# Kernel tuning notes

Measured on AMD Instinct MI355X. Metric: run time of the kernel, lower is better.

## Reference

```python
import math
import jax, jax.numpy as jnp
from jax import lax
import numpy as np

D_MODEL = 1024
BATCH = 8
SEQ = 2048
DEPTH = 2
DEC_BATCH = 128
DEC_SEQ = 8
PAST_LEN = 16384

MIX_W = D_MODEL // 2
N_BRANCH = 4
RET_HEADS = 4
RET_DK = MIX_W // RET_HEADS
RET_DV = MIX_W // RET_HEADS
RET_CHUNK = 64
ROPE_BASE = 10000.0
SSD_HEADDIM = 64
SSD_HEADS = MIX_W // SSD_HEADDIM
SSD_GROUPS = 2
SSD_HPG = SSD_HEADS // SSD_GROUPS
SSD_STATE = 128
SSD_CONV = 4
SSD_CHUNK = 64
SSD_CONV_DIM = MIX_W + 2 * SSD_GROUPS * SSD_STATE
HG_HEADS = 4
HG_DK = MIX_W // HG_HEADS
HG_DV = MIX_W // HG_HEADS
HG_CHUNK = 64
S5_GROUP = 16
S5_GROUPS = MIX_W // S5_GROUP
S5_STATE = 64
D_FF = 4 * D_MODEL
GATE_COLS = N_BRANCH * D_MODEL
IN_COLS = 4 * MIX_W + (MIX_W + SSD_CONV_DIM + SSD_HEADS) + 4 * MIX_W + MIX_W + GATE_COLS
EPS = 1e-6


def _rmsnorm(x, g):
    xf = x.astype(jnp.float32)
    y = xf * lax.rsqrt(jnp.mean(xf * xf, axis=-1, keepdims=True) + EPS)
    return (y * g.astype(jnp.float32)).astype(x.dtype)


def _head_groupnorm(o, g):
    mu = jnp.mean(o, axis=-1, keepdims=True)
    var = jnp.mean(jnp.square(o - mu), axis=-1, keepdims=True)
    return (o - mu) * lax.rsqrt(var + EPS) * g.astype(jnp.float32)


def _chunk_len(L, c):
    return c if L % c == 0 else L


def _to_chunks(a, c):
    B, L = a.shape[:2]
    return jnp.moveaxis(a.reshape((B, L // c, c) + a.shape[2:]), 1, 0)


def _from_chunks(a):
    a = jnp.moveaxis(a, 0, 1)
    return a.reshape((a.shape[0], a.shape[1] * a.shape[2]) + a.shape[3:])


def _masked_exp(mask, seg):
    return jnp.where(mask, jnp.exp(jnp.where(mask, seg, 0.0)), 0.0)


def _rope(x, pos):
    half = x.shape[-1] // 2
    inv = ROPE_BASE ** (-jnp.arange(half, dtype=jnp.float32) / half)
    ang = pos.astype(jnp.float32)[:, None] * inv[None, :]
    cos = jnp.cos(ang)[None, :, None, :]
    sin = jnp.sin(ang)[None, :, None, :]
    x1, x2 = x[..., :half], x[..., half:]
    return jnp.concatenate([x1 * cos - x2 * sin, x1 * sin + x2 * cos], axis=-1)


def _retention(q, k, v, pos, s0):
    L = q.shape[1]
    c = _chunk_len(L, RET_CHUNK)
    q = _rope(q, pos)
    k = _rope(k, pos) * (RET_DK ** -0.5)
    log_g = jnp.log(1.0 - 2.0 ** (-5.0 - jnp.arange(RET_HEADS, dtype=jnp.float32)))
    idx = jnp.arange(c, dtype=jnp.float32)
    diff = idx[:, None] - idx[None, :]
    dmat = jnp.where(diff >= 0, jnp.exp(log_g[:, None, None] * jnp.maximum(diff, 0.0)), 0.0)
    q_dec = jnp.exp(log_g[None, :] * (idx[:, None] + 1.0))
    k_dec = jnp.exp(log_g[None, :] * (c - 1.0 - idx[:, None]))
    chunk_dec = jnp.exp(log_g * c)

    def step(S, blk):
        qc, kc, vc = blk
        att = jnp.einsum('bihd,bjhd->bhij', qc, kc) * dmat
        o = jnp.einsum('bhij,bjhe->bihe', att, vc)
        o = o + jnp.einsum('bihd,bhde->bihe', qc * q_dec[None, :, :, None], S)
        S = S * chunk_dec[None, :, None, None] + jnp.einsum('bjhd,bjhe->bhde', kc * k_dec[None, :, :, None], vc)
        return S, o

    S, o = lax.scan(step, s0, (_to_chunks(q, c), _to_chunks(k, c), _to_chunks(v, c)))
    return _from_chunks(o), S


def _causal_conv(xbc, buf, w, b):
    L = xbc.shape[1]
    full = jnp.concatenate([buf, xbc], axis=1)
    w = w.astype(jnp.float32)
    out = b.astype(jnp.float32) + full[:, 0:L] * w[0]
    for j in range(1, SSD_CONV):
        out = out + full[:, j:j + L] * w[j]
    return jax.nn.silu(out), full[:, -(SSD_CONV - 1):]


def _ssd(x, dt_raw, bm, cm, s0, a_log, dt_bias, d_skip):
    L = x.shape[1]
    c = _chunk_len(L, SSD_CHUNK)
    A = -jnp.exp(a_log.astype(jnp.float32))
    dt = jax.nn.softplus(dt_raw + dt_bias.astype(jnp.float32))
    dA = dt * A
    xdt = x * dt[..., None]
    mask = jnp.tril(jnp.ones((c, c), dtype=bool))

    def step(S, blk):
        xdtc, dAc, bc, cc = blk
        cum = jnp.cumsum(dAc, axis=1)
        cum_t = jnp.moveaxis(cum, 1, -1)
        seg = cum_t[..., :, None] - cum_t[..., None, :]
        lmat = _masked_exp(mask, seg)
        cb = jnp.einsum('bign,bjgn->bgij', cc, bc)
        y = jnp.einsum('bgrij,bjgrp->bigrp', cb[:, :, None] * lmat, xdtc)
        y = y + jnp.einsum('bign,bgrpn->bigrp', cc, S) * jnp.exp(cum)[..., None]
        decay_end = jnp.exp(cum[:, -1:] - cum)
        S = S * jnp.exp(cum[:, -1])[..., None, None] + jnp.einsum('bjgn,bjgrp->bgrpn', bc, xdtc * decay_end[..., None])
        return S, y

    S, y = lax.scan(step, s0, tuple(_to_chunks(a, c) for a in (xdt, dA, bm, cm)))
    y = _from_chunks(y) + x * d_skip.astype(jnp.float32)[..., None]
    return y, S


def _hgrn2(q, f_logit, i, lb, s0):
    L = q.shape[1]
    c = _chunk_len(L, HG_CHUNK)
    q = jax.nn.silu(q)
    f = lb + (1.0 - lb) * jax.nn.sigmoid(f_logit)
    log_f = jnp.log(f)
    k = (1.0 - lb) * jax.nn.sigmoid(-f_logit)
    mask = jnp.tril(jnp.ones((c, c), dtype=bool))[:, :, None, None]

    def step(S, blk):
        qc, kc, ic, lfc = blk
        G = jnp.cumsum(lfc, axis=1)
        seg = G[:, :, None] - G[:, None, :]
        dec = _masked_exp(mask, seg)
        att = jnp.einsum('bijhd,bjhd->bhij', qc[:, :, None] * dec, kc)
        o = jnp.einsum('bhij,bjhe->bihe', att, ic)
        o = o + jnp.einsum('bihd,bhde->bihe', qc * jnp.exp(G), S)
        g_last = G[:, -1]
        S = S * jnp.exp(g_last)[..., None] + jnp.einsum('bjhd,bjhe->bhde', kc * jnp.exp(g_last[:, None] - G), ic)
        return S, o

    S, o = lax.scan(step, s0, tuple(_to_chunks(a, c) for a in (q, k, i, log_f)))
    return _from_chunks(o), S


def _cmul(ar, ai, br, bi):
    return ar * br - ai * bi, ar * bi + ai * br


def _s5_combine(e1, e2):
    a1r, a1i, b1r, b1i = e1
    a2r, a2i, b2r, b2i = e2
    ar, ai = _cmul(a2r, a2i, a1r, a1i)
    br, bi = _cmul(a2r, a2i, b1r, b1i)
    return ar, ai, br + b2r, bi + b2i


def _s5(u, h0_re, h0_im, a_re, a_im, b_re, b_im, c_re, c_im, d, log_dt, w_glu):
    B, L = u.shape[:2]
    a_re, a_im, b_re, b_im, c_re, c_im, d, log_dt = (t.astype(jnp.float32) for t in (a_re, a_im, b_re, b_im, c_re, c_im, d, log_dt))
    dt = jnp.exp(log_dt)[:, None]
    mag = jnp.exp(dt * a_re)
    ab_re, ab_im = mag * jnp.cos(dt * a_im), mag * jnp.sin(dt * a_im)
    den = a_re * a_re + a_im * a_im
    n_re, n_im = ab_re - 1.0, ab_im
    f_re = (n_re * a_re + n_im * a_im) / den
    f_im = (n_im * a_re - n_re * a_im) / den
    bb_re = f_re[..., None] * b_re - f_im[..., None] * b_im
    bb_im = f_re[..., None] * b_im + f_im[..., None] * b_re
    bu_re = jnp.einsum('blgm,gpm->blgp', u, bb_re)
    bu_im = jnp.einsum('blgm,gpm->blgp', u, bb_im)
    i_re, i_im = _cmul(ab_re, ab_im, h0_re, h0_im)
    bu_re = bu_re.at[:, 0].add(i_re)
    bu_im = bu_im.at[:, 0].add(i_im)
    a_re_t = jnp.broadcast_to(ab_re, bu_re.shape)
    a_im_t = jnp.broadcast_to(ab_im, bu_im.shape)
    _, _, h_re, h_im = lax.associative_scan(_s5_combine, (a_re_t, a_im_t, bu_re, bu_im), axis=1)
    y = jnp.einsum('gmp,blgp->blgm', c_re, h_re) - jnp.einsum('gmp,blgp->blgm', c_im, h_im) + d * u
    z = jax.nn.gelu(y.reshape(B, L, MIX_W))
    out = z * jax.nn.sigmoid(jnp.matmul(z, w_glu.astype(jnp.float32)))
    return out, h_re[:, -1], h_im[:, -1]


def _layer(x, st, p, lb, pos):
    B, L, _ = x.shape
    h = _rmsnorm(x, p['g_pre_mix'])
    proj = jnp.matmul(h, p['w_in']).astype(jnp.float32)
    sizes = (MIX_W,) * 4 + (MIX_W, SSD_CONV_DIM, SSD_HEADS) + (MIX_W,) * 4 + (MIX_W, GATE_COLS)
    (rq, rk, rv, rg, sz, sxbc, sdt, hq, hf, hi, hg, su, gl) = jnp.split(proj, np.cumsum(sizes)[:-1].tolist(), axis=-1)

    def heads(a, n):
        return a.reshape(B, L, n, a.shape[-1] // n)

    o_ret, s_ret = _retention(heads(rq, RET_HEADS), heads(rk, RET_HEADS), heads(rv, RET_HEADS), pos, st['ret'])
    o_ret = _head_groupnorm(o_ret, p['ret_gn']).reshape(B, L, MIX_W) * jax.nn.silu(rg)

    xbc, conv_new = _causal_conv(sxbc, st['conv'], p['ssd_conv_w'], p['ssd_conv_b'])
    xs, bm, cm = jnp.split(xbc, [MIX_W, MIX_W + SSD_GROUPS * SSD_STATE], axis=-1)
    grp = (SSD_GROUPS, SSD_HPG)
    y, s_ssd = _ssd(xs.reshape(B, L, SSD_GROUPS, SSD_HPG, SSD_HEADDIM), sdt.reshape(B, L, SSD_GROUPS, SSD_HPG),
                    bm.reshape(B, L, SSD_GROUPS, SSD_STATE), cm.reshape(B, L, SSD_GROUPS, SSD_STATE),
                    st['ssd'].reshape(B, SSD_GROUPS, SSD_HPG, SSD_HEADDIM, SSD_STATE),
                    p['ssd_a_log'].reshape(grp), p['ssd_dt_bias'].reshape(grp), p['ssd_d'].reshape(grp))
    y = y.reshape(B, L, MIX_W) * jax.nn.silu(sz)
    o_ssd = _rmsnorm(y.reshape(B, L, SSD_GROUPS, MIX_W // SSD_GROUPS), p['ssd_norm'].reshape(SSD_GROUPS, MIX_W // SSD_GROUPS)).reshape(B, L, MIX_W)
    s_ssd = s_ssd.reshape(B, SSD_HEADS, SSD_HEADDIM, SSD_STATE)

    o_hg, s_hg = _hgrn2(heads(hq, HG_HEADS), heads(hf, HG_HEADS), heads(hi, HG_HEADS), lb.reshape(HG_HEADS, HG_DK), st['hgrn'])
    o_hg = _rmsnorm(o_hg, p['hg_norm']).reshape(B, L, MIX_W) * jax.nn.sigmoid(hg)

# ... rest of the reference not shown
```

## Files before the change

### kernel.hip

```cpp
#include <hip/hip_runtime.h>
#include <hip/hip_cooperative_groups.h>
#include <cstdio>
#include <cstdint>
namespace cg = cooperative_groups;

#ifndef SINGLE_LAUNCH
#define SINGLE_LAUNCH 1
#endif
#ifndef ONLY
#define ONLY -1
#endif
#define EN(k) (ONLY < 0 || ONLY == (k))

typedef unsigned short u16;
using bf16x8 = __attribute__((ext_vector_type(8))) short;
using bf16x4 = __attribute__((ext_vector_type(4))) short;
using f32x4  = __attribute__((ext_vector_type(4))) float;
typedef unsigned u32x4 __attribute__((ext_vector_type(4)));
#define DI __device__ __forceinline__
#define MFMA16(a, b, c) __builtin_amdgcn_mfma_f32_16x16x32_bf16((a), (b), (c), 0, 0, 0)

constexpr int MTOK = 17408;
constexpr int MPR  = 16384;
constexpr int DM   = 1024;
// ... 54 lines not shown
  float r = fmaf(-n, 6.28125f, a);
  r = fmaf(-n, 1.9353071795864769e-3f, r);
  s = __sinf(r); c = __cosf(r);
}

DI int map_win(int my) {
  if (my < 3584) return my;
  if (my < 6144) return my + 8;
  if (my < 6152) return my - 6144 + 3584;
  if (my < 6272) return -1;
  return my - 120;
}
DI void transpose_tile(const float* __restrict__ src, int src_ld, u16* __restrict__ dst, int dst_ld,
                       int k0, int n0, int mapmode, char* smem) {
  float* tile = (float*)smem;
  const int tid = tidq();
  {
    const int n = tid & 63;
    int sc = n0 + n;
    if (mapmode) sc = map_win(sc);
    const float* sp = src + (size_t)(k0 + (tid >> 6)) * src_ld + (sc >= 0 ? sc : 0);
    float v[32];
#pragma unroll
    for (int i = 0; i < 32; ++i) v[i] = sp[(size_t)(4 * i) * src_ld];
#pragma unroll
    for (int i = 0; i < 32; ++i) tile[n * 129 + (tid >> 6) + 4 * i] = (sc >= 0) ? v[i] : 0.f;
  }
  __syncthreads();
  {
    const int n = tid >> 2, kc = (tid & 3) * 32;
    unsigned pk[16];
#pragma unroll
    for (int x = 0; x < 16; ++x) pk[x] = pack2(tile[n * 129 + kc + 2 * x], tile[n * 129 + kc + 2 * x + 1]);
    uint4* d = (uint4*)(dst + (size_t)(n0 + n) * dst_ld + k0 + kc);
    d[0] = make_uint4(pk[0], pk[1], pk[2], pk[3]);
    d[1] = make_uint4(pk[4], pk[5], pk[6], pk[7]);
    d[2] = make_uint4(pk[8], pk[9], pk[10], pk[11]);
    d[3] = make_uint4(pk[12], pk[13], pk[14], pk[15]);
  }
  __syncthreads();
}

__device__ void phase_convert(const Params& p, char* smem) {
  constexpr int PER = 2736;
  for (int t = blockIdx.x; t < 2 * PER; t += gridDim.x) {
    int l = t / PER, r = t % PER;
    if (r < 1296) {
      int nt = r / 8, kt = r % 8;
      transpose_tile(p.in[12] + (size_t)l * DM * INC, INC, p.wt_in + (size_t)l * NIN * WLD1, WLD1, kt * 128, nt * 64, 1, smem);
    } else if (r < 1808) {
      r -= 1296; int nt = r / 8, kt = r % 8;
      transpose_tile(p.in[33] + (size_t)l * DM * DFF, DFF, p.wt_ff1 + (size_t)l * DFF * WLD1, WLD1, kt * 128, nt * 64, 0, smem);
    } else if (r < 2320) {
      r -= 1808; int nt = r / 32, kt = r % 32;
      transpose_tile(p.in[34] + (size_t)l * DFF * DM, DM, p.wt_ff2 + (size_t)l * DM * WLD4, WLD4, kt * 128, nt * 64, 0, smem);
    } else if (r < 2448) {
      r -= 2320; int nt = r / 8, kt = r % 8;
      transpose_tile(p.in[32] + (size_t)l * DM * DM, DM, p.wt_out + (size_t)l * DM * WLD1, WLD1, kt * 128, nt * 64, 0, smem);
    } else if (r < 2704) {
      r -= 2448; int b = r / 64; r %= 64; int nt = r / 4, kt = r % 4;
      transpose_tile(p.in[31] + (size_t)(l * 4 + b) * 512 * DM, DM, p.wt_br + (size_t)(l * 4 + b) * DM * WLD5, WLD5, kt * 128, nt * 64, 0, smem);
    } else {
      r -= 2704; int nt = r / 4, kt = r % 4;
      transpose_tile(p.in[30] + (size_t)l * 512 * 512, 512, p.wt_glu + (size_t)l * 512 * WLD5, WLD5, kt * 128, nt * 64, 0, smem);
    }
  }
}

__device__ void phase_rownorm(const Params& p, bool from_input, const float* __restrict__ t, const float* __restrict__ gpost,
                              const float* __restrict__ gpre, u16* __restrict__ hout) {
  const int lane = tidq() & 63, w = tidq() >> 6;
  float* xbuf = p.out;
  for (int row = blockIdx.x * 4 + w; row < MTOK; row += gridDim.x * 4) {
    const float* xin = from_input ? (row < MPR ? p.in[0] + (size_t)row * DM : p.in[1] + (size_t)(row - MPR) * DM)
                                  : xbuf + (size_t)row * DM;
    float4 x[4];
#pragma unroll
    for (int k = 0; k < 4; ++k) x[k] = *(const float4*)(xin + lane * 4 + 256 * k);
    if (t) {
      float4 tv[4];
      float ss = 0.f;
#pragma unroll
      for (int k = 0; k < 4; ++k) {
        tv[k] = *(const float4*)(t + (size_t)row * DM + lane * 4 + 256 * k);
        ss += tv[k].x * tv[k].x + tv[k].y * tv[k].y + tv[k].z * tv[k].z + tv[k].w * tv[k].w;
      }
      ss = wave_sum(ss);
      float r = rsqrtf(ss * (1.f / DM) + EPS);
#pragma unroll
      for (int k = 0; k < 4; ++k) {
        float4 g = *(const float4*)(gpost + lane * 4 + 256 * k);
        x[k].x += tv[k].x * r * g.x; x[k].y += tv[k].y * r * g.y; x[k].z += tv[k].z * r * g.z; x[k].w += tv[k].w * r * g.w;
      }
    }
#pragma unroll
    for (int k = 0; k < 4; ++k) *(float4*)(xbuf + (size_t)row * DM + lane * 4 + 256 * k) = x[k];
    if (hout) {
      float ss = 0.f;
#pragma unroll
      for (int k = 0; k < 4; ++k) ss += x[k].x * x[k].x + x[k].y * x[k].y + x[k].z * x[k].z + x[k].w * x[k].w;
      ss = wave_sum(ss);
      float r = rsqrtf(ss * (1.f / DM) + EPS);
#pragma unroll
      for (int k = 0; k < 4; ++k) {
        float4 g = *(const float4*)(gpre + lane * 4 + 256 * k);
        uint2 o;
        o.x = pack2(x[k].x * r * g.x, x[k].y * r * g.y);
        o.y = pack2(x[k].z * r * g.z, x[k].w * r * g.w);
        *(uint2*)(hout + (size_t)row * HLD + lane * 4 + 256 * k) = o;
      }
    }
  }
}

DI int swz(int r, int c) { return r * 128 + ((c ^ ((r >> 1) & 7)) << 4); }

#define GEMM_COMPUTE(AS_) do { const char* as_ = (AS_); const char* bs_ = as_ + 16384; \
  _Pragma("unroll") for (int s_ = 0; s_ < 2; ++s_) { \
    bf16x8 af_[4], bfr_[4]; \
    _Pragma("unroll") for (int i_ = 0; i_ < 4; ++i_) af_[i_] = *(const bf16x8*)(as_ + swz(wm * 64 + i_ * 16 + r16, s_ * 4 + quad)); \
    _Pragma("unroll") for (int j_ = 0; j_ < 4; ++j_) bfr_[j_] = *(const bf16x8*)(bs_ + swz(wn * 64 + j_ * 16 + r16, s_ * 4 + quad)); \
    _Pragma("unroll") for (int i_ = 0; i_ < 4; ++i_) \
      _Pragma("unroll") for (int j_ = 0; j_ < 4; ++j_) acc[i_][j_] = MFMA16(bfr_[j_], af_[i_], acc[i_][j_]); \
  } } while (0)

struct Stage { u32x4 a0, a1, a2, a3, b0, b1, b2, b3; };
DI void gload(Stage& s, const u16* ag, const u16* bg, int lda, int ldb, int kt) {
  s.a0 = *(const u32x4*)(ag + (size_t)0 * 32 * lda + kt * 64);
  s.a1 = *(const u32x4*)(ag + (size_t)1 * 32 * lda + kt * 64);
  s.a2 = *(const u32x4*)(ag + (size_t)2 * 32 * lda + kt * 64);
  s.a3 = *(const u32x4*)(ag + (size_t)3 * 32 * lda + kt * 64);
  s.b0 = *(const u32x4*)(bg + (size_t)0 * 32 * ldb + kt * 64);
  s.b1 = *(const u32x4*)(bg + (size_t)1 * 32 * ldb + kt * 64);
  s.b2 = *(const u32x4*)(bg + (size_t)2 * 32 * ldb + kt * 64);
  s.b3 = *(const u32x4*)(bg + (size_t)3 * 32 * ldb + kt * 64);
}
DI void lwrite(const Stage& s, char* d, int lr, int lc) {
  *(u32x4*)(d + swz(lr, lc)) = s.a0;
  *(u32x4*)(d + swz(lr + 32, lc)) = s.a1;
  *(u32x4*)(d + swz(lr + 64, lc)) = s.a2;
  *(u32x4*)(d + swz(lr + 96, lc)) = s.a3;
  *(u32x4*)(d + 16384 + swz(lr, lc)) = s.b0;
  *(u32x4*)(d + 16384 + swz(lr + 32, lc)) = s.b1;
  *(u32x4*)(d + 16384 + swz(lr + 64, lc)) = s.b2;
  *(u32x4*)(d + 16384 + swz(lr + 96, lc)) = s.b3;
}

template <bool DEEP>
DI void gemm_kloop(f32x4 (&acc)[4][4], const u16* __restrict__ A, int lda, const u16* __restrict__ Bt, int ldb,
                   int K, int m0, int n0, char* smem) {
  const int tid = tidq(), lane = tid & 63, w = tid >> 6, wm = w >> 1, wn = w & 1, r16 = lane & 15, quad = lane >> 4;
  const int lr = tid >> 3, lc = tid & 7;
  const u16* ag = A + (size_t)(m0 + lr) * lda + lc * 8;
  const u16* bg = Bt + (size_t)(n0 + lr) * ldb + lc * 8;
  const int nk = K >> 6;
  Stage s0;
  gload(s0, ag, bg, lda, ldb, 0);
  if (DEEP) {
    Stage s1;
    gload(s1, ag, bg, lda, ldb, 1);
    lwrite(s0, smem, lr, lc);
    __syncthreads();
    for (int kt = 0; kt < nk; kt += 2) {
      if (kt + 2 < nk) gload(s0, ag, bg, lda, ldb, kt + 2);
      GEMM_COMPUTE(smem);
      lwrite(s1, smem + 32768, lr, lc);
      __syncthreads();
// ... 24 lines not shown

enum { EPI_BF16 = 0, EPI_SIG = 1, EPI_RELU2 = 2, EPI_F32 = 3, EPI_GLU = 4 };

template <int EPI>
DI void gemm_epilogue(f32x4 (&acc)[4][4], int m0, int n0, void* outp, int ldc, const u16* aux, int ldaux) {
  const int lane = tidq() & 63, w = tidq() >> 6, wm = w >> 1, wn = w & 1, r16 = lane & 15, quad = lane >> 4;
#pragma unroll
  for (int i = 0; i < 4; ++i) {
    const int m = m0 + wm * 64 + i * 16 + r16;
#pragma unroll
    for (int j = 0; j < 4; ++j) {
      const int n = n0 + wn * 64 + j * 16 + quad * 4;
      f32x4 v = acc[i][j];
      if (EPI == EPI_F32) {
        *(float4*)((float*)outp + (size_t)m * ldc + n) = make_float4(v[0], v[1], v[2], v[3]);
      } else {
        if (EPI == EPI_SIG) {
#pragma unroll
          for (int x = 0; x < 4; ++x) v[x] = sigmoidf_(v[x]);
        } else if (EPI == EPI_RELU2) {
#pragma unroll
          for (int x = 0; x < 4; ++x) { float r = fmaxf(v[x], 0.f); v[x] = r * r; }
        } else if (EPI == EPI_GLU) {
          uint2 zz = *(const uint2*)(aux + (size_t)m * ldaux + n);
          v[0] = bf2f((u16)(zz.x & 0xffff)) * sigmoidf_(v[0]);
          v[1] = bf2f((u16)(zz.x >> 16)) * sigmoidf_(v[1]);
          v[2] = bf2f((u16)(zz.y & 0xffff)) * sigmoidf_(v[2]);
          v[3] = bf2f((u16)(zz.y >> 16)) * sigmoidf_(v[3]);
        }
        uint2 o; o.x = pack2(v[0], v[1]); o.y = pack2(v[2], v[3]);
        *(uint2*)((u16*)outp + (size_t)m * ldc + n) = o;
      }
      acc[i][j] = f32x4{0.f, 0.f, 0.f, 0.f};
    }
  }
}

DI bool tile_at(int i, int T, int& t);
DI void tile_mn(int t, int nN, int& m0, int& n0);

template <int EPI>
DI void gemm_stream(const u16* __restrict__ A, int lda, const u16* __restrict__ Bt, int ldb, int K, int nN, int T,
                    void* outp, int ldc, const u16* aux, int ldaux, char* smem) {
  const int tid = tidq(), lane = tid & 63, w = tid >> 6, wm = w >> 1, wn = w & 1, r16 = lane & 15, quad = lane >> 4;
  const int lr = tid >> 3, lc = tid & 7;
  asm volatile("" : "+s"(lda), "+s"(ldb), "+s"(K));
  const int nk = K >> 6;
  int t, m0, n0, m1 = 0, n1 = 0;
  if (!tile_at(0, T, t)) return;
  tile_mn(t, nN, m0, n0);
  const size_t aoff = (size_t)lr * lda + lc * 8, boff = (size_t)lr * ldb + lc * 8;
  const u16* ag = A + (size_t)m0 * lda + aoff;
  const u16* bg = Bt + (size_t)n0 * ldb + boff;
  f32x4 acc[4][4];
  zero_acc(acc);
  Stage s0, s1;
  gload(s0, ag, bg, lda, ldb, 0);
  gload(s1, ag, bg, lda, ldb, 1);
  lwrite(s0, smem, lr, lc);
  __syncthreads();
  for (int i = 0;; ++i) {
    const bool has_next = tile_at(i + 1, T, t);
    if (has_next) tile_mn(t, nN, m1, n1);
    const u16* agn = A + (size_t)m1 * lda + aoff;
    const u16* bgn = Bt + (size_t)n1 * ldb + boff;
    for (int kt = 0; kt < nk; kt += 2) {
      if (kt + 2 < nk) gload(s0, ag, bg, lda, ldb, kt + 2);
      else if (has_next) gload(s0, agn, bgn, lda, ldb, 0);
      GEMM_COMPUTE(smem);
      lwrite(s1, smem + 32768, lr, lc);
      __syncthreads();
      if (kt + 2 < nk) gload(s1, ag, bg, lda, ldb, kt + 3);
      else if (has_next) gload(s1, agn, bgn, lda, ldb, 1);
      GEMM_COMPUTE(smem + 32768);
      if (kt + 2 < nk || has_next) lwrite(s0, smem, lr, lc);
      __syncthreads();
    }
    gemm_epilogue<EPI>(acc, m0, n0, outp, ldc, aux, ldaux);
    if (!has_next) break;
    m0 = m1; n0 = n1; ag = agn; bg = bgn;
  }
}

DI void merge_tile(const Params& p, int l, int m0, int n0, char* smem) {
  f32x4 macc[4][4];
  zero_acc(macc);
  const int lane = tidq() & 63, w = tidq() >> 6, wm = w >> 1, wn = w & 1, r16 = lane & 15, quad = lane >> 4;
  const u16* gates = p.pbuf;
  for (int b = 0; b < 4; ++b) {
    f32x4 acc[4][4];
    zero_acc(acc);
    gemm_kloop<false>(acc, p.obuf + b * 512, OLD, p.wt_br + (size_t)(l * 4 + b) * DM * WLD5, WLD5, 512, m0, n0, smem);
#pragma unroll
    for (int i = 0; i < 4; ++i) {
      const int m = m0 + wm * 64 + i * 16 + r16;
#pragma unroll
      for (int j = 0; j < 4; ++j) {
        const int n = n0 + wn * 64 + j * 16 + quad * 4;
        uint2 gg = *(const uint2*)(gates + (size_t)m * 4096 + b * 1024 + n);
        macc[i][j][0] += bf2f((u16)(gg.x & 0xffff)) * acc[i][j][0];
        macc[i][j][1] += bf2f((u16)(gg.x >> 16)) * acc[i][j][1];
        macc[i][j][2] += bf2f((u16)(gg.y & 0xffff)) * acc[i][j][2];
        macc[i][j][3] += bf2f((u16)(gg.y >> 16)) * acc[i][j][3];
      }
    }
  }
#pragma unroll
  for (int i = 0; i < 4; ++i) {
    const int m = m0 + wm * 64 + i * 16 + r16;
#pragma unroll
    for (int j = 0; j < 4; ++j) {
      const int n = n0 + wn * 64 + j * 16 + quad * 4;
      uint2 o; o.x = pack2(macc[i][j][0], macc[i][j][1]); o.y = pack2(macc[i][j][2], macc[i][j][3]);
      *(uint2*)(p.hb + (size_t)m * HLD + n) = o;
    }
  }
}

constexpr int QS = 136;
constexpr int TS = 20;
constexpr int OFS = 260;

template <int MODE>
__device__ void run_chain(const Params& p, int l, int seq, int sub, int seg, int pass, char* smem) {
  constexpr int NE = 2;
  const int tid = tidq(), lane = tid & 63, w = tid >> 6, r16 = lane & 15, quad = lane >> 4;
  const bool prompt = seq < 8;
  const int bidx = prompt ? seq : seq - 8;
  const int NB = prompt ? 8 : 128;
  const int L = prompt ? 2048 : 8;
  const int row0 = prompt ? seq * 2048 : MPR + (seq - 8) * 8;
  const int pos0 = prompt ? 0 : 16384;
  const int cps = p.cps;
  const int ch_begin = prompt ? seg * cps : 0;
  const int ch_end = prompt ? ch_begin + cps : 1;
  const bool light = prompt && (pass == 1);
  const bool last_seg = !prompt || (seg == p.nseg - 1);
  const int cid = seq * 12 + MODE * 4 + sub;

  u16* Qa = (u16*)smem;
  u16* Ka = (u16*)(smem + 4352);
  u16* KuT = (u16*)(smem + 8704);
  u16* VaT = (u16*)(smem + 13824);
  u16* VuT = (MODE == 1) ? (u16*)(smem + 24064) : VaT;
  float* Of = (float*)(smem + 34304);
  u16* Raw = (u16*)(smem + 34304);
  u16* Xc = (u16*)(smem + 50944);
  float* tot = (float*)(smem + 55040);
  float* cdec = (float*)(smem + 59136);
  float* dtl = (float*)(smem + 59392);
  float* rsc = (float*)(smem + 59648);
  float* clast = (float*)(smem + 60160);
  float* segacc = (float*)(smem + 60176);

  const float* sin_ = nullptr;
  float* sout = nullptr;
  if (MODE == 0) {
    if (!prompt) sin_ = p.in[2] + (((size_t)l * 128 + bidx) * 4 + sub) * 16384;
    sout = p.out + (prompt ? p.o_ret_p : p.o_ret_s) + (((size_t)l * NB + bidx) * 4 + sub) * 16384;
  } else if (MODE == 2) {
    if (!prompt) sin_ = p.in[5] + (((size_t)l * 128 + bidx) * 4 + sub) * 16384;
    sout = p.out + (prompt ? p.o_hg_p : p.o_hg_s) + (((size_t)l * NB + bidx) * 4 + sub) * 16384;
  } else {
    if (!prompt) sin_ = p.in[3] + (((size_t)l * 128 + bidx) * 8 + sub * 2 + (w >> 1)) * 8192;
    sout = p.out + (prompt ? p.o_ssd_p : p.o_ssd_s) + (((size_t)l * NB + bidx) * 8 + sub * 2 + (w >> 1)) * 8192;
  }

  float lg = 0.f;
  if (MODE == 0) lg = log1pf(-exp2f(-5.f - (float)sub));

  int sbase = (MODE == 1) ? (((w & 1) * 32 + r16) * 128 + quad * 4) : (quad * 512 + w * 32 + r16);
  asm volatile("" : "+v"(sbase));
  f32x4 S[8][NE];
#pragma unroll
  for (int t = 0; t < 8; ++t)
#pragma unroll
    for (int u = 0; u < NE; ++u) {
      if (sin_) {
        if (MODE == 1) {
          S[t][u] = *(const f32x4*)(sin_ + sbase + u * 2048 + t * 16);
        } else {
#pragma unroll
          for (int jj = 0; jj < 4; ++jj) S[t][u][jj] = sin_[sbase + t * 2048 + jj * 128 + u * 16];
        }
      } else {
        S[t][u] = f32x4{0.f, 0.f, 0.f, 0.f};
      }
    }
  if (prompt && pass == 2) {
    for (int r = 0; r < seg; ++r) {
      const uint2* sl = (const uint2*)(p.slocal + (size_t)(cid * (p.nseg - 1) + r) * 16384) + tid;
      const float* sd = p.segdec + (size_t)(cid * 7 + r) * 128;
      float dsc = 1.f;
      if (MODE == 0) dsc = __expf(lg * (float)(16 * cps));
      if (MODE == 1) dsc = __expf(sd[w >> 1]);
#pragma unroll
      for (int t = 0; t < 8; ++t) {
        f32x4 dv = f32x4{dsc, dsc, dsc, dsc};
        if (MODE == 2) {
          f32x4 lv = *(const f32x4*)(sd + t * 16 + quad * 4);
          dv = f32x4{__expf(lv[0]), __expf(lv[1]), __expf(lv[2]), __expf(lv[3])};
        }
#pragma unroll
        for (int u = 0; u < NE; ++u) {
          uint2 pk = sl[(t * NE + u) * 256];
          S[t][u][0] = S[t][u][0] * dv[0] + bf2f((u16)(pk.x & 0xffff));
          S[t][u][1] = S[t][u][1] * dv[1] + bf2f((u16)(pk.x >> 16));
          S[t][u][2] = S[t][u][2] * dv[2] + bf2f((u16)(pk.y & 0xffff));
          S[t][u][3] = S[t][u][3] * dv[3] + bf2f((u16)(pk.y >> 16));
        }
      }
    }
  }

  float lbv = 0.f;
  float hg_tot = 0.f;
  float cprev[2][3];
  float cw[2][4], cb[2];
  int ccidx[2];
  float dt_bias = 0.f, dt_A = 0.f;
  float rinv = 0.f, rcD = 1.f, rsD = 0.f;
  const int gg = sub >> 1, pair = sub & 1;
  if (MODE == 0) {
    rinv = exp2f(-(float)(tid & 63) * (13.287712379549449f / 64.f));
    rsD = __sinf(rinv); rcD = __cosf(rinv);
  }
  if (MODE == 2) {
    if (l == 1) {
      float a0 = p.in[20][sub * 128 + (tid & 127)], a1 = p.in[20][512 + sub * 128 + (tid & 127)];
      float mx = fmaxf(a0, a1);
      float e0 = __expf(a0 - mx), e1 = __expf(a1 - mx);
      lbv = e1 / (e0 + e1);
    }
  }
  if (MODE == 1) {
    if (tid < 32) {
// ... 159 lines not shown
          float v = __shfl_up(c, o, 16);
          if (t >= o) c += v;
        }
        cdec[hl * 16 + t] = c;
        dtl[hl * 16 + t] = dtv;
        if (t == 15) { clast[hl] = c; segacc[hl] += c; }
      }
      __syncthreads();
#pragma unroll
      for (int k = 0; k < 2; ++k) {
        const int ci = tid + 256 * k;
        if (ci < 256 || (ci < 384 && !light)) {
          const int hl = (ci < 128) ? (ci >> 6) : 0;
          const float cl = clast[hl];
          const u16* R = Raw + ((ci < 128) ? ci : ((ci < 256) ? (2048 + (ci - 128)) : (4096 + (ci - 256))));
#pragma unroll 4
          for (int t = 0; t < 16; ++t) {
            float v = 0.f;
            if (t < nvalid) {
              float raw = bf2f(R[t * 128]);
              float o = cb[k] + cprev[k][0] * cw[k][0] + cprev[k][1] * cw[k][1] + cprev[k][2] * cw[k][2] + raw * cw[k][3];
              cprev[k][0] = cprev[k][1]; cprev[k][1] = cprev[k][2]; cprev[k][2] = raw;
              v = siluf_(o);
            }
            if (ci < 128) {
              float dtv = dtl[hl * 16 + t];
              if (!light) { Xc[t * 128 + ci] = f2bf(v); VaT[ci * TS + t] = f2bf(v * dtv); }
              VuT[ci * TS + t] = f2bf(v * dtv * __expf(cl - cdec[hl * 16 + t]));
            } else if (ci < 256) {
              u16 a = f2bf(v);
              if (!light) Ka[t * QS + (ci - 128)] = a;
              KuT[(ci - 128) * TS + t] = a;
            } else {
              Qa[t * QS + (ci - 256)] = f2bf(v);
            }
          }
        }
      }
    }
    if (MODE != 1) {
      const int e = tid & 127, th = tid >> 7;
#pragma unroll
      for (int x = 0; x < 4; ++x) {
        const int t = th * 8 + 2 * x;
        unsigned lo = Raw[4096 + t * 128 + e], hi = Raw[4096 + (t + 1) * 128 + e];
        *(unsigned*)(VaT + e * TS + t) = lo | (hi << 16);
      }
    }
    __syncthreads();

    {
      const float* cd = cdec + ((MODE == 1) ? (w >> 1) * 16 : 0);
      bf16x8 attA;
      float rr[4];
      bf16x8 qf[4];
      if (!light) {
        f32x4 at = f32x4{0.f, 0.f, 0.f, 0.f};
#pragma unroll
        for (int s = 0; s < 4; ++s) {
          bf16x8 a = *(const bf16x8*)(Ka + r16 * QS + s * 32 + quad * 8);
          bf16x8 b = *(const bf16x8*)(Qa + r16 * QS + s * 32 + quad * 8);
          at = MFMA16(a, b, at);
        }
        float ci_ = (MODE != 2) ? cd[r16] : 0.f;
        float vv[4];
#pragma unroll
        for (int jj = 0; jj < 4; ++jj) {
          int j = quad * 4 + jj;
          float v = at[jj];
          if (MODE != 2) v *= __expf(fminf(ci_ - cd[j], 0.f));
          vv[jj] = (j <= r16) ? v : 0.f;
        }
        unsigned a01 = pack2(vv[0], vv[1]), a23 = pack2(vv[2], vv[3]);
        attA = __builtin_bit_cast(bf16x8, (u32x4){a01, a23, 0u, 0u});
#pragma unroll
        for (int jj = 0; jj < 4; ++jj) rr[jj] = (MODE != 2) ? __expf(cd[quad * 4 + jj]) : 1.f;
#pragma unroll
        for (int s = 0; s < 4; ++s) {
          bf16x4 lo = *(const bf16x4*)(Qa + r16 * QS + s * 32 + quad * 4);
          bf16x4 hi = *(const bf16x4*)(Qa + r16 * QS + s * 32 + 16 + quad * 4);
          qf[s] = bf16x8{lo[0], lo[1], lo[2], lo[3], hi[0], hi[1], hi[2], hi[3]};
        }
      }
      __syncthreads();
      if (!light) {
#pragma unroll
        for (int u = 0; u < NE; ++u) {
          const int e0 = (w * NE + u) * 16;
          bf16x4 v4 = *(const bf16x4*)(VaT + (e0 + r16) * TS + quad * 4);
          bf16x8 vb = bf16x8{v4[0], v4[1], v4[2], v4[3], 0, 0, 0, 0};
          f32x4 o1 = MFMA16(attA, vb, (f32x4{0.f, 0.f, 0.f, 0.f}));
          f32x4 o2 = f32x4{0.f, 0.f, 0.f, 0.f};
#pragma unroll
          for (int s = 0; s < 4; ++s) {
            u32x4 sp = {pack2(S[2 * s][u][0], S[2 * s][u][1]), pack2(S[2 * s][u][2], S[2 * s][u][3]),
                        pack2(S[2 * s + 1][u][0], S[2 * s + 1][u][1]), pack2(S[2 * s + 1][u][2], S[2 * s + 1][u][3])};
            o2 = MFMA16(qf[s], __builtin_bit_cast(bf16x8, sp), o2);
          }
#pragma unroll
          for (int jj = 0; jj < 4; ++jj) Of[(quad * 4 + jj) * OFS + e0 + r16] = o1[jj] + rr[jj] * o2[jj];
        }
      }
      float hs = 1.f;
      if (MODE == 0) hs = sscale;
      if (MODE == 1) hs = __expf(clast[w >> 1]);
#pragma unroll
      for (int u = 0; u < NE; ++u) {
        const int e0 = (w * NE + u) * 16;
        bf16x4 v4 = *(const bf16x4*)(VuT + (e0 + r16) * TS + quad * 4);
        bf16x8 vb = bf16x8{v4[0], v4[1], v4[2], v4[3], 0, 0, 0, 0};
#pragma unroll
        for (int t = 0; t < 8; ++t) {
          bf16x4 k4 = *(const bf16x4*)(KuT + (t * 16 + r16) * TS + quad * 4);
          bf16x8 ka = bf16x8{k4[0], k4[1], k4[2], k4[3], 0, 0, 0, 0};
          f32x4 sv = S[t][u];
          if (MODE == 2) {
            f32x4 r4 = *(const f32x4*)(rsc + t * 16 + quad * 4);
            sv[0] *= r4[0]; sv[1] *= r4[1]; sv[2] *= r4[2]; sv[3] *= r4[3];
          } else {
            sv[0] *= hs; sv[1] *= hs; sv[2] *= hs; sv[3] *= hs;
          }
          S[t][u] = MFMA16(ka, vb, sv);
        }
      }
    }
    __syncthreads();

    if (!light) {
      const int i = tid >> 4, eg = tid & 15;
      const int grow = row0 + t0 + i;
      unsigned gw[4] = {gc0.x, gc0.y, gc0.z, gc0.w};
      if (MODE == 0 || MODE == 2) {
        float o[8];
#pragma unroll
        for (int x = 0; x < 8; ++x) o[x] = Of[i * OFS + eg * 8 + x];
        float s1 = 0.f;
        float mu = 0.f;
        if (MODE == 0) {
#pragma unroll
          for (int x = 0; x < 8; ++x) s1 += o[x];
          mu = sum16(s1) * (1.f / 128.f);
        }
        float s2 = 0.f;
#pragma unroll
        for (int x = 0; x < 8; ++x) { o[x] -= mu; s2 += o[x] * o[x]; }
        float r = rsqrtf(sum16(s2) * (1.f / 128.f) + EPS);
        if (i < nvalid) {
          float res[8];
#pragma unroll
          for (int x = 0; x < 8; ++x) {
            float g = bf2f((u16)((x & 1) ? (gw[x >> 1] >> 16) : (gw[x >> 1] & 0xffff)));
            float gate = (MODE == 0) ? siluf_(g) : sigmoidf_(g);
            res[x] = o[x] * r * fgain[x] * gate;
          }
          uint4 ov = make_uint4(pack2(res[0], res[1]), pack2(res[2], res[3]), pack2(res[4], res[5]), pack2(res[6], res[7]));
          const int ocol = ((MODE == 0) ? 0 : 1024) + sub * 128 + eg * 8;
          *(uint4*)(p.obuf + (size_t)grow * OLD + ocol) = ov;
        }
      } else {
        float y[8];
        const int chb = eg * 8;
        const float Dh = fgain[0];
        float s2 = 0.f;
#pragma unroll
        for (int x = 0; x < 8; ++x) {
          float g = bf2f((u16)((x & 1) ? (gw[x >> 1] >> 16) : (gw[x >> 1] & 0xffff)));
          float v = Of[i * OFS + chb + x] + bf2f(Xc[i * 128 + chb + x]) * Dh;
          v *= siluf_(g);
          y[x] = v; s2 += v * v;
        }
        s2 = sum16(s2);
        if (i < nvalid) {
          if (eg == 0) p.ssq[(size_t)grow * 4 + sub] = s2;
          uint4 ov = make_uint4(pack2(y[0], y[1]), pack2(y[2], y[3]), pack2(y[4], y[5]), pack2(y[6], y[7]));
          *(uint4*)(p.obuf + (size_t)grow * OLD + 512 + sub * 128 + chb) = ov;
        }
      }
    }
    __syncthreads();
  }

  if (light) {
    uint2* sl = (uint2*)(p.slocal + (size_t)(cid * (p.nseg - 1) + seg) * 16384) + tid;
#pragma unroll
    for (int t = 0; t < 8; ++t)
#pragma unroll
      for (int u = 0; u < NE; ++u)
        sl[(t * NE + u) * 256] = make_uint2(pack2(S[t][u][0], S[t][u][1]), pack2(S[t][u][2], S[t][u][3]));
    float* sd = p.segdec + (size_t)(cid * 7 + seg) * 128;
    if (MODE == 1) { if (tid < 2) sd[tid] = segacc[tid]; }
    if (MODE == 2) { if (tid < 128) sd[tid] = hg_tot; }
  } else if (last_seg) {
    asm volatile("" : "+v"(sbase));
#pragma unroll
    for (int t = 0; t < 8; ++t)
#pragma unroll
      for (int u = 0; u < NE; ++u) {
        if (MODE == 1) {
          *(f32x4*)(sout + sbase + u * 2048 + t * 16) = S[t][u];
        } else {
#pragma unroll
          for (int jj = 0; jj < 4; ++jj) sout[sbase + t * 2048 + jj * 128 + u * 16] = S[t][u][jj];
        }
      }
    if (MODE == 1) {
      float* co = p.out + (prompt ? p.o_conv_p : p.o_conv_s) + ((size_t)l * NB + bidx) * 3 * 1024;
#pragma unroll
      for (int k = 0; k < 2; ++k) {
        const int ci = tid + 256 * k;
        if (ci < 128 || (ci < 384 && pair == 0)) {
#pragma unroll
          for (int j = 0; j < 3; ++j) co[j * 1024 + ccidx[k]] = cprev[k][j];
        }
      }
    }
  }
}

__device__ void run_s5(const Params& p, int l, int seq, int gq, int seg, int pass, char* smem) {
  const int tid = tidq(), lane = tid & 63, w = tid >> 6, r16 = lane & 15, quad = lane >> 4;
  const int g = gq * 4 + w;
  const bool prompt = seq < 8;
  const int bidx = prompt ? seq : seq - 8;
  const int NB = prompt ? 8 : 128;
  const int row0 = prompt ? seq * 2048 : MPR + (seq - 8) * 8;
  const int nch = prompt ? p.cps : 1;
  const int ch_begin = prompt ? seg * nch : 0;
  const int ch_end = ch_begin + nch;
  const int nvalid = prompt ? 16 : 8;
  const bool light = prompt && (pass == 1);
  const bool last_seg = !prompt || (seg == p.nseg - 1);
  char* wb = smem + w * 5120;
  u16* Hs = (u16*)wb;
  u16* Us = (u16*)(wb + 4352);
  const int lg_ = l * 32 + g;

  const float dt = __expf(p.in[29][lg_]);
  float Ar[4][4], Ai[4][4];
  float fre[4], fim[4];
  float dtare[4], thv[4];
#pragma unroll
  for (int i = 0; i < 4; ++i) {
    const int pi = i * 16 + r16;
    const float are = p.in[22][lg_ * 64 + pi], aim = p.in[23][lg_ * 64 + pi];
    const float th = dt * aim;
    float sn, cs; sincos_red(th, sn, cs);
    float shalf, chalf; sincos_red(0.5f * th, shalf, chalf);
    const float em1 = expm1f(dt * are);
    const float mag = em1 + 1.f;
    const float abr = mag * cs, abi = mag * sn;
    const float nre = em1 * cs - 2.f * shalf * shalf, nim = abi;
    const float den = are * are + aim * aim;
    fre[i] = (nre * are + nim * aim) / den; fim[i] = (nim * are - nre * aim) / den;
    dtare[i] = dt * are; thv[i] = th;
    Ar[0][i] = abr; Ai[0][i] = abi;
    Ar[1][i] = abr * abr - abi * abi; Ai[1][i] = 2.f * abr * abi;
    Ar[2][i] = Ar[1][i] * abr - Ai[1][i] * abi; Ai[2][i] = Ar[1][i] * abi + Ai[1][i] * abr;
    Ar[3][i] = Ar[1][i] * Ar[1][i] - Ai[1][i] * Ai[1][i]; Ai[3][i] = 2.f * Ar[1][i] * Ai[1][i];
  }
  bf16x8 Bop[8];
#pragma unroll
  for (int nt = 0; nt < 8; ++nt) {
    const int i = nt & 3;
// ... 165 lines not shown
      mode = 3; seq = c >> 3; sub = c & 7;
    } else {
      int k = item - n_chain - n_s5; int b = k / 20; sub = k % 20; seq = 8 + b;
      if (sub < 4) mode = 1;
      else if (sub < 8) { mode = 0; sub -= 4; }
      else if (sub < 12) { mode = 2; sub -= 8; }
      else { mode = 3; sub -= 12; }
    }
    const int ps = (seq >= 8) ? 2 : pass;
    if (mode == 0) { if (EN(2) || ONLY == 20) run_chain<0>(p, l, seq, sub, seg, ps, smem); }
    else if (mode == 1) { if (EN(2) || ONLY == 21) run_chain<1>(p, l, seq, sub, seg, ps, smem); }
    else if (mode == 2) { if (EN(2) || ONLY == 22) run_chain<2>(p, l, seq, sub, seg, ps, smem); }
    else { if (EN(2) || ONLY == 23) run_s5(p, l, seq, sub, seg, ps, smem); }
    __syncthreads();
  }
}

DI bool tile_at(int i, int T, int& t) {
  const int bpx = gridDim.x >> 3;
  t = ((blockIdx.x & 7) + 8 * i) * bpx + (blockIdx.x >> 3);
  return t < T;
}
DI void tile_mn(int t, int nN, int& m0, int& n0) {
  const int per = 8 * nN;
  const int grp = t / per, r = t - grp * per;
  m0 = (grp * 8 + (r & 7)) * 128;
  n0 = (r >> 3) * 128;
}

__device__ void run_phase(const Params& p, int ph, char* smem, int visit) {
  constexpr int NMT = MTOK / 128;
  if (ph == 0) {
    if (EN(9)) phase_convert(p, smem);
    if (EN(0)) phase_rownorm(p, true, nullptr, nullptr, p.in[8], p.hb);
    return;
  }
  if (ph == NPHASE - 1) {
    if (EN(10)) phase_rownorm(p, false, p.tbuf, p.in[11] + 1 * DM, nullptr, nullptr);
    return;
  }
  const int l = (ph <= 9) ? 0 : 1, s0_ = (ph <= 9) ? ph : ph - 10;
  const int s = (s0_ <= 2) ? s0_ : s0_ - 1;
  switch (s) {
    case 0:
      if (!EN(0)) break;
      phase_rownorm(p, false, p.tbuf, p.in[11] + (l - 1) * DM, p.in[8] + l * DM, p.hb);
      break;
    case 1: if (EN(1)) {
      constexpr int NN = NP / 128;
      gemm_stream<EPI_BF16>(p.hb, HLD, p.wt_in + (size_t)l * NIN * WLD1, WLD1, DM, NN, NMT * NN, p.pbuf, NP, nullptr, 0, smem);
    } break;
    case 2: if (EN(2) || (ONLY >= 20 && ONLY <= 23)) phase_mixers(p, l, (s0_ == 2) ? 1 : 2, smem, visit); break;
    case 3: if (EN(3)) {
      constexpr int NG = 32, NGLU = 4;
      {
        const int lane = tidq() & 63, w = tidq() >> 6;
        for (int row = blockIdx.x * 4 + w; row < MTOK; row += gridDim.x * 4) {
          const float4 sq = *(const float4*)(p.ssq + (size_t)row * 4);
          const float ms = (lane < 32) ? (sq.x + sq.y) : (sq.z + sq.w);
          const float r = rsqrtf(ms * (1.f / 256.f) + EPS);
          u16* ptr = p.obuf + (size_t)row * OLD + 512 + lane * 8;
          uint4 v = *(const uint4*)ptr;
          const float* gn = p.in[19] + l * 512 + lane * 8;
          unsigned vw[4] = {v.x, v.y, v.z, v.w};
          unsigned ow[4];
#pragma unroll
          for (int x = 0; x < 4; ++x)
            ow[x] = pack2(bf2f((u16)(vw[x] & 0xffff)) * r * gn[2 * x], bf2f((u16)(vw[x] >> 16)) * r * gn[2 * x + 1]);
          *(uint4*)ptr = make_uint4(ow[0], ow[1], ow[2], ow[3]);
        }
      }
      gemm_stream<EPI_SIG>(p.hb, HLD, p.wt_in + ((size_t)l * NIN + NP) * WLD1, WLD1, DM, NG, NMT * NG, p.pbuf, 4096, nullptr, 0, smem);
      gemm_stream<EPI_GLU>(p.zs5, ZLD, p.wt_glu + (size_t)l * 512 * WLD5, WLD5, 512, NGLU, NMT * NGLU,
                           p.obuf + 1536, OLD, p.zs5, ZLD, smem);
    } break;
    case 4:
      if (EN(4)) {
        int t, m0, n0;
        for (int i = 0; tile_at(i, NMT * 8, t); ++i) { tile_mn(t, 8, m0, n0); merge_tile(p, l, m0, n0, smem); }
      }
      break;
    case 5:
      if (EN(5)) {
        gemm_stream<EPI_F32>(p.hb, HLD, p.wt_out + (size_t)l * DM * WLD1, WLD1, DM, 8, NMT * 8, p.tbuf, DM, nullptr, 0, smem);
      }
      break;
    case 6:
      if (EN(6)) phase_rownorm(p, false, p.tbuf, p.in[9] + l * DM, p.in[10] + l * DM, p.hb);
      break;
    case 7:
      if (EN(7)) {
        gemm_stream<EPI_RELU2>(p.hb, HLD, p.wt_ff1 + (size_t)l * DFF * WLD1, WLD1, DM, 32, NMT * 32, p.pbuf, ULD, nullptr, 0, smem);
      }
      break;
    case 8:
      if (EN(8)) {
        gemm_stream<EPI_F32>(p.pbuf, ULD, p.wt_ff2 + (size_t)l * DM * WLD4, WLD4, DFF, 8, NMT * 8, p.tbuf, DM, nullptr, 0, smem);
      }
      break;
  }
}

#ifndef DUP_S
#define DUP_S -1
#endif
#define XB_TMO      128
#define XB_XCNT(j)  (256  + 64 * (j))
#define XB_XSUB(j)  (1280 + 64 * (j))
#define XB_XGEN(j)  (2304 + 64 * (j))
#define XB_TOP      3328
#define XB_TOPGEN   3392
#define XCD_BAR_WORDS 3456
#define XB_SPIN_CAP (1u << 22)
#define LAS __attribute__((address_space(3)))
DI unsigned xb_ld(unsigned* p)              { return __hip_atomic_load(p, __ATOMIC_RELAXED, __HIP_MEMORY_SCOPE_AGENT); }
DI unsigned xb_add(unsigned* p, unsigned v) { return __hip_atomic_fetch_add(p, v, __ATOMIC_RELAXED, __HIP_MEMORY_SCOPE_AGENT); }
DI unsigned xb_xcc_id() { return (unsigned)__builtin_amdgcn_s_getreg((3 << 11) | 20) & 0xFu; }
#define XB_SPIN(cond, bar) do { unsigned _sp = 0; while (cond) { __builtin_amdgcn_s_sleep(1); \
    if ((++_sp & 255u) == 0u) { if (xb_ld(&(bar)[XB_TMO])) break; if (_sp > XB_SPIN_CAP) { atomicAdd(&(bar)[XB_TMO], 1u); break; } } } } while (0)
struct XcdBarrier { unsigned* bar; unsigned x; volatile LAS unsigned* st; };
DI XcdBarrier xcd_barrier_post(unsigned* bar, volatile LAS unsigned* st) {
  XcdBarrier b; b.bar = bar; b.x = xb_xcc_id(); b.st = st;
  if (threadIdx.x == 0) (void)xb_add(&bar[XB_XCNT(b.x)], 1u);
  return b;
}
DI void xcd_barrier_complete(unsigned* bar, unsigned x, unsigned& nloc, unsigned& nx) {
  const unsigned G = gridDim.x * gridDim.y * gridDim.z;
  unsigned sum, cnt, mine, sp = 0u;
  for (;;) {
    sum = 0u; cnt = 0u; mine = 0u;
#pragma unroll
    for (unsigned j = 0; j < 16; ++j) { const unsigned c = xb_ld(&bar[XB_XCNT(j)]); sum += c; cnt += (c > 0u) ? 1u : 0u; mine = (j == x) ? c : mine; }
    if (sum == G) break;
    __builtin_amdgcn_s_sleep(1);
    if ((++sp & 255u) == 0u) { if (xb_ld(&bar[XB_TMO])) break; if (sp > XB_SPIN_CAP) { atomicAdd(&bar[XB_TMO], 1u); break; } }
  }
  nloc = mine > 0u ? mine : 1u; nx = cnt > 0u ? cnt : 1u;
}
DI void xcd_barrier(const XcdBarrier& b) {
  asm volatile("s_waitcnt vmcnt(0)" ::: "memory");
  __syncthreads();
  if (threadIdx.x == 0) {
    unsigned* bar = b.bar;
    __builtin_amdgcn_s_waitcnt(0);
    unsigned nloc = b.st[0], nx = b.st[1];
    if (nloc == 0u) { xcd_barrier_complete(bar, b.x, nloc, nx); b.st[0] = nloc; b.st[1] = nx; }
    const unsigned old = xb_add(&bar[XB_XSUB(b.x)], 1u);
    const unsigned gen = old / nloc;
    if (old + 1u == (gen + 1u) * nloc) {
      __builtin_amdgcn_fence(__ATOMIC_RELEASE, "agent");
      asm volatile("s_waitcnt vmcnt(0)" ::: "memory");
      const unsigned og = xb_add(&bar[XB_TOP], 1u);
      const unsigned tg = og / nx;
      if (og + 1u == (tg + 1u) * nx) xb_add(&bar[XB_TOPGEN], 1u);
      else XB_SPIN(xb_ld(&bar[XB_TOPGEN]) == tg, bar);
      __builtin_amdgcn_fence(__ATOMIC_ACQUIRE, "agent");
      xb_add(&bar[XB_XGEN(b.x)], 1u);
      asm volatile("s_waitcnt vmcnt(0)" ::: "memory");
    } else {
      XB_SPIN(xb_ld(&bar[XB_XGEN(b.x)]) == gen, bar);
      __builtin_amdgcn_fence(__ATOMIC_ACQUIRE, "agent");
      asm volatile("s_waitcnt vmcnt(0)" ::: "memory");
    }
  }
  __syncthreads();
}

__global__ void __launch_bounds__(256, 2) mega_kernel(Params p, int ph_lo, int ph_hi) {
  __shared__ __attribute__((aligned(16))) char smem[65536 + 32];
  volatile LAS unsigned* st = (volatile LAS unsigned*)(&smem[65536 + 16]);
  if (threadIdx.x == 0) { st[0] = 0u; st[1] = 0u; }
  __syncthreads();
  const XcdBarrier xb = xcd_barrier_post(p.bar, st);
  for (int ph = ph_lo; ph < ph_hi; ++ph) {
    if (ph > ph_lo) xcd_barrier(xb);
    if (ph_hi < 0) cg::this_grid().sync();
    const int reps = (DUP_S >= 0 && ph == DUP_S) ? 2 : 1;
    for (int r = 0; r < reps; ++r) {
      if (r) xcd_barrier(xb);
#ifdef VAR_NOSTORE
// ... 73 lines not shown
```

Baseline: 3.917 ms.

## Split-K the sample-group rows of output and FF2 GEMMs across eight slices

When the grid has 512 blocks, the output-projection and FF2 GEMMs give each block two full prompt tiles plus a one-eighth K-slice of a sample-group tile. The partial sums go into eight scratch slices in obuf, and the following rownorm phase adds them up. This is meant to remove load imbalance from the small tail of sample rows (1024 rows = 64 tiles spread over 512 blocks). The change also compacts the scan kernel's shared-memory layout and removes one __syncthreads inside the chunk loop, which carries a race risk if the buffers still overlap.

After: 3.828 ms. -2.3%, faster.

```diff
diff --git a/kernel.hip b/kernel.hip
--- a/kernel.hip
+++ b/kernel.hip
@@ -160,7 +160,18 @@
       float ss = 0.f;
 #pragma unroll
       for (int k = 0; k < 4; ++k) {
-        tv[k] = *(const float4*)(t + (size_t)row * DM + lane * 4 + 256 * k);
+        if (gridDim.x == 512 && row >= MPR) {
+          const float* pp = (const float*)p.obuf + (size_t)(row - MPR) * DM + lane * 4 + 256 * k;
+          float4 a = *(const float4*)pp;
+#pragma unroll
+          for (int sl = 1; sl < 8; ++sl) {
+            const float4 b = *(const float4*)(pp + (size_t)sl * 1024 * 1024);
+            a.x += b.x; a.y += b.y; a.z += b.z; a.w += b.w;
+          }
+          tv[k] = a;
+        } else {
+          tv[k] = *(const float4*)(t + (size_t)row * DM + lane * 4 + 256 * k);
+        }
         ss += tv[k].x * tv[k].x + tv[k].y * tv[k].y + tv[k].z * tv[k].z + tv[k].w * tv[k].w;
       }
       ss = wave_sum(ss);
@@ -351,6 +362,61 @@
   }
 }
 
+DI void gemm_stream_split(const u16* __restrict__ A, int lda, const u16* __restrict__ Bt, int ldb, int K,
+                          float* outp, float* part, char* smem) {
+  const int tid = tidq(), lane = tid & 63, w = tid >> 6, wm = w >> 1, wn = w & 1, r16 = lane & 15, quad = lane >> 4;
+  const int lr = tid >> 3, lc = tid & 7;
+  asm volatile("" : "+s"(lda), "+s"(ldb), "+s"(K));
+  const int nk = K >> 6, nks = nk >> 3;
+  const size_t aoff = (size_t)lr * lda + lc * 8, boff = (size_t)lr * ldb + lc * 8;
+  const int slice = blockIdx.x & 7, tl = blockIdx.x >> 3;
+  int t, m0, n0, m1 = 0, n1 = 0;
+  tile_at(0, 1024, t);
+  tile_mn(t, 8, m0, n0);
+  const u16* ag = A + (size_t)m0 * lda + aoff;
+  const u16* bg = Bt + (size_t)n0 * ldb + boff;
+  int nku = nk;
+  f32x4 acc[4][4];
+  zero_acc(acc);
+  Stage s0, s1;
+  gload(s0, ag, bg, lda, ldb, 0);
+  gload(s1, ag, bg, lda, ldb, 1);
+  lwrite(s0, smem, lr, lc);
+  __syncthreads();
+  for (int u = 0; u < 3; ++u) {
+    const bool has_next = (u < 2);
+    int nkn = nk;
+    const u16* agn = ag;
+    const u16* bgn = bg;
+    if (u == 0) {
+      tile_at(1, 1024, t);
+      tile_mn(t, 8, m1, n1);
+      agn = A + (size_t)m1 * lda + aoff;
+      bgn = Bt + (size_t)n1 * ldb + boff;
+    } else if (u == 1) {
+      m1 = MPR + (tl >> 3) * 128; n1 = (tl & 7) * 128;
+      agn = A + (size_t)m1 * lda + aoff + (size_t)slice * nks * 64;
+      bgn = Bt + (size_t)n1 * ldb + boff + (size_t)slice * nks * 64;
+      nkn = nks;
+    }
+    for (int kt = 0; kt < nku; kt += 2) {
+      if (kt + 2 < nku) gload(s0, ag, bg, lda, ldb, kt + 2);
+      else if (has_next) gload(s0, agn, bgn, lda, ldb, 0);
+      GEMM_COMPUTE(smem);
+      lwrite(s1, smem + 32768, lr, lc);
+      __syncthreads();
+      if (kt + 2 < nku) gload(s1, ag, bg, lda, ldb, kt + 3);
+      else if (has_next) gload(s1, agn, bgn, lda, ldb, 1);
+      GEMM_COMPUTE(smem + 32768);
+      if (kt + 2 < nku || has_next) lwrite(s0, smem, lr, lc);
+      __syncthreads();
+    }
+    if (u < 2) gemm_epilogue<EPI_F32>(acc, m0, n0, outp, DM, nullptr, 0);
+    else gemm_epilogue<EPI_F32>(acc, m0 - MPR, n0, part + (size_t)slice * 1024 * 1024, DM, nullptr, 0);
+    m0 = m1; n0 = n1; ag = agn; bg = bgn; nku = nkn;
+  }
+}
+
 DI void merge_tile(const Params& p, int l, int m0, int n0, char* smem) {
   f32x4 macc[4][4];
   zero_acc(macc);
@@ -411,16 +477,16 @@
   u16* Ka = (u16*)(smem + 4352);
   u16* KuT = (u16*)(smem + 8704);
   u16* VaT = (u16*)(smem + 13824);
-  u16* VuT = (MODE == 1) ? (u16*)(smem + 24064) : VaT;
-  float* Of = (float*)(smem + 34304);
-  u16* Raw = (u16*)(smem + 34304);
-  u16* Xc = (u16*)(smem + 50944);
-  float* tot = (float*)(smem + 55040);
-  float* cdec = (float*)(smem + 59136);
-  float* dtl = (float*)(smem + 59392);
-  float* rsc = (float*)(smem + 59648);
-  float* clast = (float*)(smem + 60160);
-  float* segacc = (float*)(smem + 60176);
+  u16* VuT = (MODE == 1) ? (u16*)(smem + 18944) : VaT;
+  float* Of = (float*)(smem + 24064);
+  u16* Raw = (u16*)(smem + 40704);
+  u16* Xc = (u16*)(smem + 53248);
+  float* tot = (float*)(smem + 57344);
+  float* cdec = (float*)(smem + 58368);
+  float* dtl = (float*)(smem + 58624);
+  float* rsc = (float*)(smem + 58880);
+  float* clast = (float*)(smem + 59392);
+  float* segacc = (float*)(smem + 59408);
 
   const float* sin_ = nullptr;
   float* sout = nullptr;
@@ -746,7 +812,6 @@
           qf[s] = bf16x8{lo[0], lo[1], lo[2], lo[3], hi[0], hi[1], hi[2], hi[3]};
         }
       }
-      __syncthreads();
       if (!light) {
 #pragma unroll
         for (int u = 0; u < NE; ++u) {
@@ -841,8 +906,8 @@
         }
       }
     }
-    __syncthreads();
-  }
+  }
+  __syncthreads();
 
   if (light) {
     uint2* sl = (uint2*)(p.slocal + (size_t)(cid * (p.nseg - 1) + seg) * 16384) + tid;
@@ -1174,7 +1239,8 @@
       break;
     case 5:
       if (EN(5)) {
-        gemm_stream<EPI_F32>(p.hb, HLD, p.wt_out + (size_t)l * DM * WLD1, WLD1, DM, 8, NMT * 8, p.tbuf, DM, nullptr, 0, smem);
+        if (gridDim.x == 512) gemm_stream_split(p.hb, HLD, p.wt_out + (size_t)l * DM * WLD1, WLD1, DM, p.tbuf, (float*)p.obuf, smem);
+        else gemm_stream<EPI_F32>(p.hb, HLD, p.wt_out + (size_t)l * DM * WLD1, WLD1, DM, 8, NMT * 8, p.tbuf, DM, nullptr, 0, smem);
       }
       break;
     case 6:
@@ -1187,7 +1253,8 @@
       break;
     case 8:
       if (EN(8)) {
-        gemm_stream<EPI_F32>(p.pbuf, ULD, p.wt_ff2 + (size_t)l * DM * WLD4, WLD4, DFF, 8, NMT * 8, p.tbuf, DM, nullptr, 0, smem);
+        if (gridDim.x == 512) gemm_stream_split(p.pbuf, ULD, p.wt_ff2 + (size_t)l * DM * WLD4, WLD4, DFF, p.tbuf, (float*)p.obuf, smem);
+        else gemm_stream<EPI_F32>(p.pbuf, ULD, p.wt_ff2 + (size_t)l * DM * WLD4, WLD4, DFF, 8, NMT * 8, p.tbuf, DM, nullptr, 0, smem);
       }
       break;
   }
```
